# Optimization experiments

Hardware: AMD Instinct MI355X
Metric: run time of the kernel (lower is better)

The kernel has to match this reference:

```python
"""Hybrid streaming-encoder layer: parallel multi-scale causal pooling mixer and chunked gated linear attention (GLA), both Mamba-style SiLU-gated, merged by per-channel sigmoid gates (Griffin-style), with adaLN conditioning and RMSNorm.

Inputs:  x (BATCH, SEQ, D_MODEL) float32, c (BATCH, D_MODEL) float32, per-layer parameters stacked over DEPTH.
Output:  y (BATCH, SEQ, D_MODEL).
"""
import jax, jax.numpy as jnp
from jax import lax
import numpy as np

D_MODEL = 1024
BATCH = 8
SEQ = 4096
DEPTH = 1

CHUNK = 64
EPS = 1e-6

POOL_WIDTH = D_MODEL
POOL_WINDOWS = (2, 4, 8, 16)
POOL_GROUPS = len(POOL_WINDOWS)
POOL_GROUP_DIM = POOL_WIDTH // POOL_GROUPS

GLA_HEADS = 4
GLA_KEY_DIM = D_MODEL // 2
GLA_VAL_DIM = D_MODEL
GLA_HEAD_K = GLA_KEY_DIM // GLA_HEADS
GLA_HEAD_V = GLA_VAL_DIM // GLA_HEADS
GLA_GATE_RANK = 16
GLA_GATE_NORMALIZER = 16.0

SPLITS = (
    POOL_WIDTH,
    POOL_WIDTH,
    GLA_KEY_DIM,
    GLA_KEY_DIM,
    GLA_VAL_DIM,
    GLA_VAL_DIM,
    GLA_GATE_RANK,
    D_MODEL,
    D_MODEL,
)
IN_WIDTH = sum(SPLITS)
SPLIT_POINTS = tuple(int(v) for v in np.cumsum(SPLITS)[:-1])


def rmsnorm(x, gain):
    xf = x.astype(jnp.float32)
    y = xf * lax.rsqrt(jnp.mean(xf * xf, axis=-1, keepdims=True) + EPS)
    return (y * gain.astype(jnp.float32)).astype(x.dtype)


def causal_multiscale_pool(u):
    """u: (B,S,POOL_WIDTH) -> trailing-window mean minus token, (B,S,G,Cg)."""
    B, S, _ = u.shape
    ug = u.reshape(B, S, POOL_GROUPS, POOL_GROUP_DIM).astype(jnp.float32)
    cs = jnp.cumsum(ug, axis=1)
    t = jnp.arange(1, S + 1, dtype=jnp.float32)
    outs = []
    for gi, w in enumerate(POOL_WINDOWS):
        csg = cs[:, :, gi]
        prev = jnp.pad(csg, ((0, 0), (w, 0), (0, 0)))[:, :S]
        cnt = jnp.minimum(t, float(w))[None, :, None]
        outs.append((csg - prev) / cnt)
    mean = jnp.stack(outs, axis=2)
    return (mean - ug).astype(u.dtype)


def gla_chunked(q, k, v, log_a):
    """Causal GLA. q,k,log_a: (B,S,H,dk); v: (B,S,H,dv) -> (B,S,H,dv).
    S_t = diag(a_t) S_{t-1} + k_t^T v_t ; o_t = q_t S_t, computed chunkwise."""
    B, S, H, dk = q.shape
    dv = v.shape[-1]
    N = S // CHUNK

    def to_chunks(t):
        return t.reshape(B, N, CHUNK, H, -1).transpose(0, 3, 1, 2, 4)

    qc = to_chunks(q.astype(jnp.float32)) * (dk ** -0.5)
    kc = to_chunks(k.astype(jnp.float32))
    vc = to_chunks(v.astype(jnp.float32))
    gc = to_chunks(log_a.astype(jnp.float32))
    b = jnp.cumsum(gc, axis=3)
    b_last = b[:, :, :, -1:, :]
    q_dec = qc * jnp.exp(b)
    k_inv = kc * jnp.exp(-b)
    k_to_end = kc * jnp.exp(b_last - b)
    decay_chunk = jnp.exp(b_last[:, :, :, 0, :])

    mask = jnp.tril(jnp.ones((CHUNK, CHUNK), dtype=bool))
    scores = jnp.einsum('bhnid,bhnjd->bhnij', q_dec, k_inv)
    scores = jnp.where(mask, scores, 0.0)
    o_intra = jnp.einsum('bhnij,bhnjv->bhniv', scores, vc)

    def step(state, inp):
        q_n, k_n, v_n, dec_n = inp
        o_n = jnp.einsum('bhid,bhdv->bhiv', q_n, state)
        state = state * dec_n[..., None] + jnp.einsum('bhjd,bhjv->bhdv', k_n, v_n)
        return state, o_n

    xs = (q_dec.transpose(2, 0, 1, 3, 4), k_to_end.transpose(2, 0, 1, 3, 4),
          vc.transpose(2, 0, 1, 3, 4), decay_chunk.transpose(2, 0, 1, 3))
    s0 = jnp.zeros((B, H, dk, dv), jnp.float32)
    _, o_inter = lax.scan(step, s0, xs)
    o = o_intra + o_inter.transpose(1, 2, 0, 3, 4)
    return o.transpose(0, 2, 3, 1, 4).reshape(B, S, H, dv).astype(q.dtype)


def hybrid_layer(x, c, g_norm, w_ada, b_ada, w_in, w_pool_group, pool_scale,
                 w_alpha_up, b_alpha, g_gla_head, w_pool_out, w_gla_out, w_out):
    B, S, D = x.shape
    mod = jax.nn.silu(c) @ w_ada + b_ada
    shift, scale, gate = jnp.split(mod, 3, axis=-1)
    h = rmsnorm(x, g_norm) * (1.0 + scale[:, None]) + shift[:, None]

    z = h @ w_in
    (pv, pg, q, k, v, gg, a_low, mg_pool, mg_gla) = jnp.split(z, SPLIT_POINTS, axis=-1)

    pooled = causal_multiscale_pool(pv)
    mixed = jnp.einsum('bsgc,gcd->bsgd', pooled, w_pool_group).reshape(B, S, POOL_WIDTH)
    y_pool = mixed * pool_scale * jax.nn.silu(pg)

    log_a = jax.nn.log_sigmoid((a_low @ w_alpha_up + b_alpha).astype(jnp.float32)) / GLA_GATE_NORMALIZER
    o = gla_chunked(q.reshape(B, S, GLA_HEADS, GLA_HEAD_K),
                    k.reshape(B, S, GLA_HEADS, GLA_HEAD_K),
                    v.reshape(B, S, GLA_HEADS, GLA_HEAD_V),
                    log_a.reshape(B, S, GLA_HEADS, GLA_HEAD_K))
    o = rmsnorm(o, g_gla_head).reshape(B, S, GLA_VAL_DIM)
    y_gla = o * jax.nn.silu(gg)

    merged = (jax.nn.sigmoid(mg_pool) * (y_pool @ w_pool_out)
              + jax.nn.sigmoid(mg_gla) * (y_gla @ w_gla_out))
    out = merged @ w_out
    return x + gate[:, None] * out


def setup_inputs(seed: int = 0) -> dict:
    key = jax.random.key(seed)
    ks = jax.random.split(key, 16)
    D = D_MODEL
    f32 = jnp.float32
    nrm = lambda k, shape, s: (jax.random.normal(k, shape, f32) * s)
    return {
        "x": nrm(ks[0], (BATCH, SEQ, D), 1.0),
        "c": nrm(ks[1], (BATCH, D), 1.0),
        "g_norm": 1.0 + nrm(ks[2], (DEPTH, D), 0.02),
        "w_ada": nrm(ks[3], (DEPTH, D, 3 * D), 0.5 * D ** -0.5),
        "b_ada": nrm(ks[4], (DEPTH, 3 * D), 0.02),
        "w_in": nrm(ks[5], (DEPTH, D, IN_WIDTH), D ** -0.5),
        "w_pool_group": nrm(ks[6], (DEPTH, POOL_GROUPS, POOL_GROUP_DIM, POOL_GROUP_DIM), POOL_GROUP_DIM ** -0.5),
        "pool_scale": 1.0 + nrm(ks[7], (DEPTH, POOL_WIDTH), 0.1),
        "w_alpha_up": nrm(ks[8], (DEPTH, GLA_GATE_RANK, GLA_KEY_DIM), GLA_GATE_RANK ** -0.5),
        "b_alpha": nrm(ks[9], (DEPTH, GLA_KEY_DIM), 0.1),
        "g_gla_head": 1.0 + nrm(ks[10], (DEPTH, GLA_HEAD_V), 0.02),
        "w_pool_out": nrm(ks[11], (DEPTH, POOL_WIDTH, D), POOL_WIDTH ** -0.5),
        "w_gla_out": nrm(ks[12], (DEPTH, GLA_VAL_DIM, D), GLA_VAL_DIM ** -0.5),
        "w_out": nrm(ks[13], (DEPTH, D, D), D ** -0.5),
        "g_final": 1.0 + nrm(ks[14], (D,), 0.02),
    }


def reference(x, c, g_norm, w_ada, b_ada, w_in, w_pool_group, pool_scale,
              w_alpha_up, b_alpha, g_gla_head, w_pool_out, w_gla_out, w_out, g_final):
    h = x
    for l in range(DEPTH):
        h = hybrid_layer(h, c, g_norm[l], w_ada[l], b_ada[l], w_in[l], w_pool_group[l],
                         pool_scale[l], w_alpha_up[l], b_alpha[l], g_gla_head[l],
                         w_pool_out[l], w_gla_out[l], w_out[l])
    return rmsnorm(h, g_final)
```

## Files before the change

### kernel.hip

```cpp
#include <hip/hip_runtime.h>
#include <hip/hip_cooperative_groups.h>
#include <cstdio>
namespace cg = cooperative_groups;

#define LAS __attribute__((address_space(3)))
typedef unsigned short bf16_t;
typedef short bf16x8 __attribute__((ext_vector_type(8)));
typedef float f32x4 __attribute__((ext_vector_type(4)));
typedef unsigned u32x4 __attribute__((ext_vector_type(4)));
typedef unsigned u32x2 __attribute__((ext_vector_type(2)));

constexpr int DM = 1024, NB = 8, SEQ = 4096, MTOK = NB * SEQ;
constexpr int INW = 7184, ZN = 7168, ZLD = 7168;
constexpr int ZC_PV = 0, ZC_SPG = 1024, ZC_Q = 2048, ZC_K = 2560, ZC_V = 3072, ZC_SGG = 4096, ZC_SMP = 5120, ZC_SMG = 6144;
constexpr int ZC_YPOOL = 0, ZC_MERGED = 1024, ZC_POOLED = 2048, ZC_T = 2048, ZC_YGLA = 4096;
constexpr float EPSV = 1e-6f;
constexpr size_t WS_Z = 0;
constexpr size_t WS_WINT = WS_Z + (size_t)MTOK * ZLD * 2;
constexpr size_t WS_WPGT = WS_WINT + (size_t)ZN * 1024 * 2;
constexpr size_t WS_WPOT = WS_WPGT + (size_t)1024 * 256 * 2;
constexpr size_t WS_WGOT = WS_WPOT + (size_t)1024 * 1024 * 2;
constexpr size_t WS_WOT = WS_WGOT + (size_t)1024 * 1024 * 2;
constexpr size_t WS_MOD = WS_WOT + (size_t)1024 * 1024 * 2;
constexpr size_t WS_ALOW = WS_MOD + (size_t)8 * 3072 * 4;
// ... 148 lines not shown

struct EpiZ {
    static constexpr bool PERM = true;
    bf16_t* Z;
    template <int ACT> __device__ __forceinline__ void run(const AccT& acc, const pg8::Unit& u, int, int, int, int) const {
        const int t_ = fresh_tid(), l_ = t_ & 63, w_ = __builtin_amdgcn_readfirstlane(t_ >> 6), wr = w_ >> 2, wc = w_ & 3, fr = l_ & 15, fq = l_ >> 4;
        const int row0 = u.pm * 256 + wr * 64 + fr, col0 = u.pn * 256 + wc * 32 + 8 * fq;
#pragma unroll
        for (int ai = 0; ai < 2; ++ai)
#pragma unroll
            for (int m = 0; m < 4; ++m) { bf16_t* rowp = Z + (size_t)(row0 + ai * 128 + m * 16) * ZLD + col0;
#pragma unroll
                for (int bj = 0; bj < 2; ++bj) { f32x4 v0 = acc[ai][bj][m][0], v1 = acc[ai][bj][m][1];
                    if (ACT == 1) {
#pragma unroll
                        for (int j = 0; j < 4; ++j) { v0[j] = silu_f(v0[j]); v1[j] = silu_f(v1[j]); } }
                    if (ACT == 2) {
#pragma unroll
                        for (int j = 0; j < 4; ++j) { v0[j] = sigmoid_f(v0[j]); v1[j] = sigmoid_f(v1[j]); } }
                    *(u32x4*)(rowp + bj * 128) = pack8(v0, v1); } }
    }
    __device__ __forceinline__ void operator()(const AccT& acc, const pg8::Unit& u, int wr, int wc, int fr, int fq) const {
        const int pn = u.pn;
        if ((pn >= 4 && pn < 8) || (pn >= 16 && pn < 20)) run<1>(acc, u, wr, wc, fr, fq);
        else if (pn >= 20) run<2>(acc, u, wr, wc, fr, fq);
        else run<0>(acc, u, wr, wc, fr, fq);
    }
};
struct EpiPool {
    static constexpr bool PERM = true;
    bf16_t* Z; const float* pool_scale;
    __device__ __forceinline__ void operator()(const AccT& acc, const pg8::Unit& u, int, int, int, int) const {
        const int t_ = fresh_tid(), l_ = t_ & 63, w_ = __builtin_amdgcn_readfirstlane(t_ >> 6), wr = w_ >> 2, wc = w_ & 3, fr = l_ & 15, fq = l_ >> 4;
        const int row0 = u.pm * 256 + wr * 64 + fr, col0 = u.pn * 256 + wc * 32 + 8 * fq;
#pragma unroll
        for (int bj = 0; bj < 2; ++bj) { const f32x4 s0 = *(const f32x4*)(pool_scale + col0 + bj * 128), s1 = *(const f32x4*)(pool_scale + col0 + bj * 128 + 4);
#pragma unroll
            for (int ai = 0; ai < 2; ++ai)
#pragma unroll
                for (int m = 0; m < 4; ++m) { bf16_t* rowp = Z + (size_t)(row0 + ai * 128 + m * 16) * ZLD + col0 + bj * 128;
                    f32x4 g0, g1; unpack8(*(const u32x4*)(rowp + ZC_SPG), g0, g1);
                    *(u32x4*)(rowp + ZC_YPOOL) = pack8(acc[ai][bj][m][0] * s0 * g0, acc[ai][bj][m][1] * s1 * g1);
                    if (m & 1) asm volatile("" ::: "memory"); } }
    }
};
struct EpiT {
    static constexpr bool PERM = true;
    bf16_t* Z;
    __device__ __forceinline__ void operator()(const AccT& acc, const pg8::Unit& u, int, int, int, int) const {
        const int t_ = fresh_tid(), l_ = t_ & 63, w_ = __builtin_amdgcn_readfirstlane(t_ >> 6), wr = w_ >> 2, wc = w_ & 3, fr = l_ & 15, fq = l_ >> 4;
        const int row0 = u.pm * 256 + wr * 64 + fr, col0 = u.pn * 256 + wc * 32 + 8 * fq;
#pragma unroll
        for (int ai = 0; ai < 2; ++ai)
#pragma unroll
            for (int m = 0; m < 4; ++m)
#pragma unroll
                for (int bj = 0; bj < 2; ++bj) { bf16_t* rowp = Z + (size_t)(row0 + ai * 128 + m * 16) * ZLD + col0 + bj * 128;
                    f32x4 g0, g1; unpack8(*(const u32x4*)(rowp + ZC_SMP), g0, g1);
                    *(u32x4*)(rowp + ZC_T) = pack8(acc[ai][bj][m][0] * g0, acc[ai][bj][m][1] * g1);
                    if (bj) asm volatile("" ::: "memory"); }
    }
};
struct EpiMerge {
    static constexpr bool PERM = true;
    bf16_t* Z;
    __device__ __forceinline__ void operator()(const AccT& acc, const pg8::Unit& u, int, int, int, int) const {
        const int t_ = fresh_tid(), l_ = t_ & 63, w_ = __builtin_amdgcn_readfirstlane(t_ >> 6), wr = w_ >> 2, wc = w_ & 3, fr = l_ & 15, fq = l_ >> 4;
        const int row0 = u.pm * 256 + wr * 64 + fr, col0 = u.pn * 256 + wc * 32 + 8 * fq;
#pragma unroll
        for (int ai = 0; ai < 2; ++ai)
#pragma unroll
            for (int m = 0; m < 4; ++m)
#pragma unroll
                for (int bj = 0; bj < 2; ++bj) { bf16_t* rowp = Z + (size_t)(row0 + ai * 128 + m * 16) * ZLD + col0 + bj * 128;
                    f32x4 g0, g1, t0, t1; unpack8(*(const u32x4*)(rowp + ZC_SMG), g0, g1); unpack8(*(const u32x4*)(rowp + ZC_T), t0, t1);
                    *(u32x4*)(rowp + ZC_MERGED) = pack8(t0 + acc[ai][bj][m][0] * g0, t1 + acc[ai][bj][m][1] * g1);
                    if (bj) asm volatile("" ::: "memory"); }
    }
};
struct EpiU {
    static constexpr bool PERM = true;
    bf16_t* Z;
    __device__ __forceinline__ void operator()(const AccT& acc, const pg8::Unit& u, int, int, int, int) const {
        const int t_ = fresh_tid(), l_ = t_ & 63, w_ = __builtin_amdgcn_readfirstlane(t_ >> 6), wr = w_ >> 2, wc = w_ & 3, fr = l_ & 15, fq = l_ >> 4;
        const int row0 = u.pm * 256 + wr * 64 + fr, col0 = u.pn * 256 + wc * 32 + 8 * fq;
#pragma unroll
        for (int ai = 0; ai < 2; ++ai)
#pragma unroll
            for (int m = 0; m < 4; ++m)
#pragma unroll
                for (int bj = 0; bj < 2; ++bj)
                    *(u32x4*)(Z + (size_t)(row0 + ai * 128 + m * 16) * ZLD + col0 + bj * 128 + ZC_T) = pack8(acc[ai][bj][m][0], acc[ai][bj][m][1]);
    }
};

__device__ __forceinline__ void tr_item(const float* W, int ldw, int K, bf16_t* WT, int row_off, float* scr, int kb, int nb, int lane) {
    const int k0 = 64 * kb, n0 = 32 * nb;
#pragma unroll 8
    for (int i = 0; i < 32; ++i) { const int kk = 2 * i + (lane >> 5); scr[kk * 33 + (lane & 31)] = W[(size_t)(k0 + kk) * ldw + n0 + (lane & 31)]; }
    LDS_WAIT();
    const int c = lane & 7;
#pragma unroll
    for (int j = 0; j < 4; ++j) { const int n = (lane >> 3) + 8 * j; const float* s = scr + (8 * c) * 33 + n;
        u32x4 o; o.x = cvt_pk_bf16(s[0 * 33], s[1 * 33]); o.y = cvt_pk_bf16(s[2 * 33], s[3 * 33]); o.z = cvt_pk_bf16(s[4 * 33], s[5 * 33]); o.w = cvt_pk_bf16(s[6 * 33], s[7 * 33]);
        *(u32x4*)(WT + (size_t)(row_off + n0 + n) * K + k0 + 8 * c) = o; }
    LDS_WAIT();
}
__device__ __forceinline__ void phase0(const Params& p, unsigned char* shm) {
    const int tid = fresh_tid(), lane = tid & 63, wave = __builtin_amdgcn_readfirstlane(tid >> 6);
    float* mod = (float*)(p.ws + WS_MOD);
    if (blockIdx.x < 192) {
        float* sc = (float*)shm; float* red = (float*)(shm + 32768);
        for (int i = tid; i < 8192; i += 512) sc[i] = silu_f(p.c[i]);
        __syncthreads();
        const int col = tid & 15, ks = tid >> 4, n = blockIdx.x * 16 + col;
        float a[8];
#pragma unroll
        for (int b = 0; b < 8; ++b) a[b] = 0.f;
#pragma unroll 4
        for (int kk = 0; kk < 32; ++kk) { const int k = ks * 32 + kk; const float w = p.w_ada[(size_t)k * 3072 + n];
#pragma unroll
            for (int b = 0; b < 8; ++b) a[b] += sc[b * 1024 + k] * w; }
#pragma unroll
        for (int b = 0; b < 8; ++b) red[(ks * 8 + b) * 16 + col] = a[b];
        __syncthreads();
        if (tid < 128) { const int b = tid >> 4, cc = tid & 15, nn = blockIdx.x * 16 + cc; float s = p.b_ada[nn];
            for (int k2 = 0; k2 < 32; ++k2) s += red[(k2 * 8 + b) * 16 + cc];
            mod[b * 3072 + nn] = s; }
        __syncthreads();
    }
    float* scr = (float*)(shm + wave * 8448);
    const int gw = blockIdx.x * 8 + wave, NGW = gridDim.x * 8;
    bf16_t* WinT = (bf16_t*)(p.ws + WS_WINT); bf16_t* WpgT = (bf16_t*)(p.ws + WS_WPGT);
    bf16_t* WpoT = (bf16_t*)(p.ws + WS_WPOT); bf16_t* WgoT = (bf16_t*)(p.ws + WS_WGOT); bf16_t* WoT = (bf16_t*)(p.ws + WS_WOT);
    constexpr int I1 = 16 * 160, I2 = 16 * 64, I3 = 4 * 4 * 8, I4 = 16 * 32;
    for (int it = gw; it < I1 + I2 + I3 + 3 * I4; it += NGW) {
        int r = it;
        if (r < I1) { tr_item(p.w_in, INW, 1024, WinT, 0, scr, r / 160, r % 160, lane); continue; } r -= I1;
        if (r < I2) { tr_item(p.w_in + 5136, INW, 1024, WinT, 5120, scr, r / 64, r % 64, lane); continue; } r -= I2;
        if (r < I3) { const int g = r >> 5, q = r & 31; tr_item(p.w_pg + (size_t)g * 65536, 256, 256, WpgT, g * 256, scr, q >> 3, q & 7, lane); continue; } r -= I3;
        if (r < I4) { tr_item(p.w_po, 1024, 1024, WpoT, 0, scr, r >> 5, r & 31, lane); continue; } r -= I4;
        if (r < I4) { tr_item(p.w_go, 1024, 1024, WgoT, 0, scr, r >> 5, r & 31, lane); continue; } r -= I4;
        tr_item(p.w_out, 1024, 1024, WoT, 0, scr, r >> 5, r & 31, lane);
    }
}

__device__ __forceinline__ void phase1(const Params& p, unsigned char* shm, int vid) {
    const int tid = fresh_tid(), lane = tid & 63, wave = __builtin_amdgcn_readfirstlane(tid >> 6);
    float* WA = (float*)shm;
    for (int i = tid; i < 16384; i += 512) { const int k = i >> 4, r = i & 15; WA[(((k & 3) << 8) + (k >> 2)) * 16 + r] = p.w_in[(size_t)k * INW + 5120 + r]; }
    __syncthreads();
    const float* mod = (const float*)(p.ws + WS_MOD);
    bf16_t* H = (bf16_t*)((unsigned char*)p.out + DO_H); float* ALOW = (float*)(p.ws + WS_ALOW);
    for (int kr = 0; kr < 16; ++kr) {
        const int row = (vid & 7) * SEQ + (vid >> 3) * 8 + wave + 256 * kr;
        const int b = row >> 12;
        const f32x4* xr = (const f32x4*)(p.x + (size_t)row * DM) + lane;
        f32x4 v[4]; float s = 0.f;
#pragma unroll
        for (int j = 0; j < 4; ++j) { v[j] = xr[64 * j]; s += (v[j][0] * v[j][0] + v[j][1] * v[j][1]) + (v[j][2] * v[j][2] + v[j][3] * v[j][3]); }
        const float rstd = 1.0f / sqrtf(wave_sum(s) * (1.f / DM) + EPSV);
        float acc[16];
#pragma unroll
        for (int r = 0; r < 16; ++r) acc[r] = 0.f;
#pragma unroll
        for (int j = 0; j < 4; ++j) { const int k = 4 * lane + 256 * j;
            const f32x4 g4 = *(const f32x4*)(p.g_norm + k), sh = *(const f32x4*)(mod + b * 3072 + k), sc = *(const f32x4*)(mod + b * 3072 + 1024 + k);
            const f32x4 h = v[j] * rstd * g4 * (sc + 1.0f) + sh;
            u32x2 w; w.x = cvt_pk_bf16(h[0], h[1]); w.y = cvt_pk_bf16(h[2], h[3]);
            *(u32x2*)(H + (size_t)row * DM + k) = w;
#pragma unroll
            for (int e = 0; e < 4; ++e) { const f32x4* wp = (const f32x4*)(WA + (e * 256 + lane + 64 * j) * 16);
#pragma unroll
                for (int q = 0; q < 4; ++q) { const f32x4 wv = wp[q];
                    acc[4 * q + 0] += h[e] * wv[0]; acc[4 * q + 1] += h[e] * wv[1]; acc[4 * q + 2] += h[e] * wv[2]; acc[4 * q + 3] += h[e] * wv[3]; }
                asm volatile("" ::: "memory"); } }
        float outv = 0.f;
#pragma unroll
        for (int r = 0; r < 16; ++r) { const float t = wave_sum(acc[r]); if (lane == r) outv = t; }
        if (lane < 16) ALOW[(size_t)row * 16 + lane] = outv;
    }
}

constexpr int QP = 136;
__device__ __forceinline__ void phase3(const Params& p, unsigned char* shm, int vid) {
    const int tid = fresh_tid(), lane = tid & 63, wave = __builtin_amdgcn_readfirstlane(tid >> 6);
    bf16_t* qd_s = (bf16_t*)shm; bf16_t* ki_s = (bf16_t*)(shm + 64 * QP * 2);
    float* al_s = (float*)(shm + 2 * 64 * QP * 2); float* gsum = al_s + 1024;
    const bf16_t* Z = (const bf16_t*)(p.ws + WS_Z); const float* ALOW = (const float*)(p.ws + WS_ALOW);
    bf16_t* QD = (bf16_t*)((unsigned char*)p.out + DO_QD); bf16_t* KET = (bf16_t*)((unsigned char*)p.out + DO_KET);
    bf16_t* PG = (bf16_t*)(p.ws + WS_PG); float* DEC = (float*)(p.ws + WS_DEC);
    const int d = tid & 127, tg = tid >> 7;
    for (int ku = 0; ku < 8; ++ku) {
        const int u = (vid & 7) * 256 + (vid >> 3) + 32 * ku;
        const int bh = u >> 6, n = u & 63, b = bh >> 2, h = bh & 3; const int row0 = b * SEQ + n * 64;
        if (tid < 256) *(f32x4*)(al_s + tid * 4) = *(const f32x4*)(ALOW + (size_t)row0 * 16 + tid * 4);
        float wup[16];
#pragma unroll
        for (int r = 0; r < 16; ++r) wup[r] = p.w_up[r * 512 + h * 128 + d];
        const float ba = p.b_alpha[h * 128 + d];
        __syncthreads();
        float bl[16]; float run = 0.f;
#pragma unroll
        for (int i = 0; i < 16; ++i) { const float* al = al_s + (tg * 16 + i) * 16; float xg = ba;
#pragma unroll
            for (int r = 0; r < 16; ++r) xg += al[r] * wup[r];
            const float ls = fminf(xg, 0.f) - __logf(1.0f + __expf(-fabsf(xg)));
            run += ls * 0.0625f; bl[i] = run; }
        gsum[tg * 128 + d] = run;
        __syncthreads();
        float prefix = 0.f, total = 0.f;
#pragma unroll
        for (int g2 = 0; g2 < 4; ++g2) { const float gs = gsum[g2 * 128 + d]; total += gs; if (g2 < tg) prefix += gs; }
        float kev[16];
#pragma unroll
        for (int i = 0; i < 16; ++i) { const int t = tg * 16 + i; const float bb = bl[i] + prefix;
            const float q = bf1(Z[(size_t)(row0 + t) * ZLD + ZC_Q + h * 128 + d]), k = bf1(Z[(size_t)(row0 + t) * ZLD + ZC_K + h * 128 + d]);
            const float qdv = q * 0.08838834764831845f * __expf(bb), kiv = k * __expf(-bb); kev[i] = k * __expf(total - bb);
            const unsigned pk = cvt_pk_bf16(qdv, kiv);
            qd_s[t * QP + d] = (bf16_t)(pk & 0xffffu); ki_s[t * QP + d] = (bf16_t)(pk >> 16); }
        { u32x4 w0, w1;
          w0.x = cvt_pk_bf16(kev[0], kev[1]); w0.y = cvt_pk_bf16(kev[2], kev[3]); w0.z = cvt_pk_bf16(kev[4], kev[5]); w0.w = cvt_pk_bf16(kev[6], kev[7]);
          w1.x = cvt_pk_bf16(kev[8], kev[9]); w1.y = cvt_pk_bf16(kev[10], kev[11]); w1.z = cvt_pk_bf16(kev[12], kev[13]); w1.w = cvt_pk_bf16(kev[14], kev[15]);
          bf16_t* kp = KET + ((((size_t)u * 8 + (d >> 4)) * 2 + (tg >> 1)) * 64 + (tg & 1) * 32 + (d & 15)) * 8; *(u32x4*)kp = w0; *(u32x4*)(kp + 128) = w1; }
        if (tg == 0) DEC[u * 128 + d] = __expf(total);
        __syncthreads();
        const int it = wave >> 1, fr = lane & 15, fq = lane >> 4;
        bf16x8 aq[4];
#pragma unroll
        for (int kk = 0; kk < 4; ++kk) aq[kk] = *(const bf16x8*)(qd_s + (it * 16 + fr) * QP + kk * 32 + fq * 8);
        if ((wave & 1) == 0) {
#pragma unroll
            for (int kk = 0; kk < 4; ++kk) *(bf16x8*)(QD + ((((size_t)u * 4 + it) * 4 + kk) * 64 + lane) * 8) = aq[kk]; }
#pragma unroll
        for (int j2 = 0; j2 < 2; ++j2) { const int jt = (wave & 1) * 2 + j2; f32x4 acc = (f32x4){0.f, 0.f, 0.f, 0.f};
            if (jt <= it) {
#pragma unroll
                for (int kk = 0; kk < 4; ++kk) { const bf16x8 bk = *(const bf16x8*)(ki_s + (jt * 16 + fr) * QP + kk * 32 + fq * 8);
                    acc = __builtin_amdgcn_mfma_f32_16x16x32_bf16(bk, aq[kk], acc, 0, 0, 0); } }
            const int i = it * 16 + fr, j0 = jt * 16 + fq * 4;
#pragma unroll
            for (int e = 0; e < 4; ++e) if (j0 + e > i) acc[e] = 0.f;
            u32x2 w; w.x = cvt_pk_bf16(acc[0], acc[1]); w.y = cvt_pk_bf16(acc[2], acc[3]);
            *(u32x2*)(PG + ((((size_t)u * 4 + it) * 2 + (jt >> 1)) * 64 + ((jt & 1) * 2 + (fq >> 1)) * 16 + fr) * 8 + (fq & 1) * 4) = w; }
        __syncthreads();
    }
}

constexpr int VP = 72, SP = 136;
struct ScanRegs { bf16x8 Pf[2], Qf[4], Kf[2]; f32x4 decv; u32x2 vv; };
__device__ __forceinline__ void scan_load(ScanRegs& r, const bf16_t* PG, const bf16_t* QD, const bf16_t* KET, const float* DEC, const bf16_t* Z,
                                          int u, int row0, int h, int s, int it, int dt, int fr, int fq, int vj, int vc) {
#pragma unroll
    for (int kk = 0; kk < 2; ++kk) r.Pf[kk] = *(const bf16x8*)(PG + ((((size_t)u * 4 + it) * 2 + kk) * 64 + fq * 16 + fr) * 8);
#pragma unroll
    for (int kk = 0; kk < 4; ++kk) r.Qf[kk] = *(const bf16x8*)(QD + ((((size_t)u * 4 + it) * 4 + kk) * 64 + fq * 16 + fr) * 8);
#pragma unroll
    for (int kk = 0; kk < 2; ++kk) r.Kf[kk] = *(const bf16x8*)(KET + ((((size_t)u * 8 + dt) * 2 + kk) * 64 + fq * 16 + fr) * 8);
    r.decv = *(const f32x4*)(DEC + u * 128 + dt * 16 + fq * 4);
    r.vv = *(const u32x2*)(Z + (size_t)(row0 + vj) * ZLD + ZC_V + h * 256 + s * 32 + vc);
}
__device__ __forceinline__ void scan_step(const ScanRegs& r, f32x4 (&sacc)[2], bf16_t* vT, bf16_t* ST, bf16_t* O, int buf, int row0, int h, int s,
                                          int it, int ct, int dt, int fr, int fq, int vj, int vc) {
    bf16_t* vb = vT + buf * 32 * VP;
    vb[(vc + 0) * VP + vj] = (bf16_t)(r.vv.x & 0xffffu); vb[(vc + 1) * VP + vj] = (bf16_t)(r.vv.x >> 16);
    vb[(vc + 2) * VP + vj] = (bf16_t)(r.vv.y & 0xffffu); vb[(vc + 3) * VP + vj] = (bf16_t)(r.vv.y >> 16);
    __syncthreads();
    bf16x8 Vf[2][2], Vo[2], Sf[4];
#pragma unroll
    for (int c2 = 0; c2 < 2; ++c2)
#pragma unroll
        for (int kk = 0; kk < 2; ++kk) Vf[c2][kk] = *(const bf16x8*)(vb + (c2 * 16 + fr) * VP + kk * 32 + fq * 8);
#pragma unroll
    for (int kk = 0; kk < 2; ++kk) Vo[kk] = *(const bf16x8*)(vb + (ct * 16 + fr) * VP + kk * 32 + fq * 8);
    const bf16_t* sb = ST + buf * 32 * SP;
#pragma unroll
    for (int kk = 0; kk < 4; ++kk) Sf[kk] = *(const bf16x8*)(sb + (ct * 16 + fr) * SP + kk * 32 + fq * 8);
    f32x4 oacc = (f32x4){0.f, 0.f, 0.f, 0.f};
#pragma unroll
    for (int kk = 0; kk < 2; ++kk) oacc = __builtin_amdgcn_mfma_f32_16x16x32_bf16(Vo[kk], r.Pf[kk], oacc, 0, 0, 0);
#pragma unroll
    for (int kk = 0; kk < 4; ++kk) oacc = __builtin_amdgcn_mfma_f32_16x16x32_bf16(Sf[kk], r.Qf[kk], oacc, 0, 0, 0);
    { u32x2 w; w.x = cvt_pk_bf16(oacc[0], oacc[1]); w.y = cvt_pk_bf16(oacc[2], oacc[3]);
      *(u32x2*)(O + (size_t)(row0 + it * 16 + fr) * 1024 + h * 256 + s * 32 + ct * 16 + fq * 4) = w; }
    bf16_t* sn = ST + (buf ^ 1) * 32 * SP;
#pragma unroll
    for (int c2 = 0; c2 < 2; ++c2) { sacc[c2] = sacc[c2] * r.decv;
#pragma unroll
        for (int kk = 0; kk < 2; ++kk) sacc[c2] = __builtin_amdgcn_mfma_f32_16x16x32_bf16(r.Kf[kk], Vf[c2][kk], sacc[c2], 0, 0, 0);
        u32x2 w; w.x = cvt_pk_bf16(sacc[c2][0], sacc[c2][1]); w.y = cvt_pk_bf16(sacc[c2][2], sacc[c2][3]);
        *(u32x2*)(sn + (c2 * 16 + fr) * SP + dt * 16 + fq * 4) = w; }
}
__device__ __forceinline__ void phase4(const Params& p, unsigned char* shm, int vid) {
    const int tid = fresh_tid(), lane = tid & 63, wave = __builtin_amdgcn_readfirstlane(tid >> 6);
    bf16_t* vT = (bf16_t*)shm;
    bf16_t* ST = (bf16_t*)(shm + 2 * 32 * VP * 2);
    bf16_t* Z = (bf16_t*)(p.ws + WS_Z);
    const bf16_t* QD = (const bf16_t*)((unsigned char*)p.out + DO_QD); const bf16_t* KET = (const bf16_t*)((unsigned char*)p.out + DO_KET);
    const bf16_t* PG = (const bf16_t*)(p.ws + WS_PG); const float* DEC = (const float*)(p.ws + WS_DEC);
    bf16_t* O = (bf16_t*)((unsigned char*)p.out + DO_O);
    const int fr = lane & 15, fq = lane >> 4, it = wave >> 1, ct = wave & 1, dt = wave;
    {
        const int b = vid & 7, h = vid >> 6, s = (vid >> 3) & 7, bh = b * 4 + h;
        for (int i = tid; i < 32 * SP; i += 512) ST[i] = 0;
        f32x4 sacc[2]; sacc[0] = (f32x4){0.f, 0.f, 0.f, 0.f}; sacc[1] = sacc[0];
        const int vj = tid >> 3, vc = (tid & 7) * 4;
        const int u0 = bh * 64, r0 = b * SEQ;
        ScanRegs r0s, r1s, r2s, r3s;
#define SCAN_LD(R, N) do { const int n_ = (N) < 64 ? (N) : 63; scan_load(R, PG, QD, KET, DEC, Z, u0 + n_, r0 + n_ * 64, h, s, it, dt, fr, fq, vj, vc); } while (0)
#define SCAN_ST(R, N) scan_step(R, sacc, vT, ST, O, (N) & 1, r0 + (N) * 64, h, s, it, ct, dt, fr, fq, vj, vc)
        SCAN_LD(r0s, 0); SCAN_LD(r1s, 1); SCAN_LD(r2s, 2);
        for (int n = 0; n < 64; n += 4) {
            SCAN_LD(r3s, n + 3); SCAN_ST(r0s, n);
            SCAN_LD(r0s, n + 4); SCAN_ST(r1s, n + 1);
            SCAN_LD(r1s, n + 5); SCAN_ST(r2s, n + 2);
            SCAN_LD(r2s, n + 6); SCAN_ST(r3s, n + 3);
        }
#undef SCAN_LD
#undef SCAN_ST
        __syncthreads();
    }
    {
        const int item = (vid >> 3) * 512 + tid;
        const int cv = item & 127, b = vid & 7, t0 = (item >> 7) * 32, c = cv * 8, w = 2 << (cv >> 5);
        const bf16_t* src = Z + (size_t)b * SEQ * ZLD + ZC_PV + c; bf16_t* dst = Z + (size_t)b * SEQ * ZLD + ZC_POOLED + c;
        f32x4 s0 = (f32x4){0.f, 0.f, 0.f, 0.f}, s1 = s0;
        for (int j = 1; j <= w; ++j) { const int t = t0 - j; if (t >= 0) { f32x4 a0, a1; unpack8(*(const u32x4*)(src + (size_t)t * ZLD), a0, a1); s0 += a0; s1 += a1; } }
        for (int tb = t0; tb < t0 + 32; tb += 8) {
            u32x4 cur[8], old[8];
#pragma unroll
            for (int e = 0; e < 8; ++e) { cur[e] = *(const u32x4*)(src + (size_t)(tb + e) * ZLD);
                const int to = tb + e - w; old[e] = *(const u32x4*)(src + (size_t)(to >= 0 ? to : 0) * ZLD); }
#pragma unroll
            for (int e = 0; e < 8; ++e) { const int t = tb + e;
                f32x4 c0, c1; unpack8(cur[e], c0, c1); s0 += c0; s1 += c1;
                if (t - w >= 0) { f32x4 a0, a1; unpack8(old[e], a0, a1); s0 -= a0; s1 -= a1; }
                const float inv = 1.0f / (float)((t + 1 < w) ? (t + 1) : w);
                *(u32x4*)(dst + (size_t)t * ZLD) = pack8(s0 * inv - c0, s1 * inv - c1); }
        }
    }
}

__device__ __forceinline__ void phase5a(const Params& p, int vid) {
    const int tid = fresh_tid(), lane = tid & 63, wave = __builtin_amdgcn_readfirstlane(tid >> 6);
    bf16_t* Z = (bf16_t*)(p.ws + WS_Z); const bf16_t* O = (const bf16_t*)((unsigned char*)p.out + DO_O);
    for (int kr = 0; kr < 16; ++kr) {
        const int row = (vid & 7) * SEQ + (vid >> 3) * 8 + wave + 256 * kr;
#pragma unroll
        for (int j = 0; j < 2; ++j) { const int c = 8 * lane + 512 * j;
            f32x4 o0, o1; unpack8(*(const u32x4*)(O + (size_t)row * 1024 + c), o0, o1);
            float ss = (o0[0] * o0[0] + o0[1] * o0[1]) + (o0[2] * o0[2] + o0[3] * o0[3]) + (o1[0] * o1[0] + o1[1] * o1[1]) + (o1[2] * o1[2] + o1[3] * o1[3]);
#pragma unroll
            for (int of = 1; of < 32; of <<= 1) ss += __shfl_xor(ss, of);
            const float rstd = 1.0f / sqrtf(ss * (1.f / 256.f) + EPSV);
            const f32x4 g0 = *(const f32x4*)(p.g_gla + (c & 255)), g1 = *(const f32x4*)(p.g_gla + (c & 255) + 4);
            bf16_t* zp = Z + (size_t)row * ZLD + ZC_SGG + c;
            f32x4 s0, s1; unpack8(*(const u32x4*)zp, s0, s1);
            *(u32x4*)zp = pack8(o0 * rstd * g0 * s0, o1 * rstd * g1 * s1); }
    }
}
__device__ __forceinline__ void phase8(const Params& p, int vid) {
    const int tid = fresh_tid(), lane = tid & 63, wave = __builtin_amdgcn_readfirstlane(tid >> 6);
    const bf16_t* Z = (const bf16_t*)(p.ws + WS_Z); const float* gate = (const float*)(p.ws + WS_MOD) + (size_t)(vid & 7) * 3072 + 2048;
    f32x4 gt[4], gf[4];
#pragma unroll
    for (int j = 0; j < 4; ++j) { gt[j] = *(const f32x4*)(gate + 4 * lane + 256 * j); gf[j] = *(const f32x4*)(p.g_final + 4 * lane + 256 * j); }
    for (int kr = 0; kr < 16; kr += 2) {
        const int rowa = (vid & 7) * SEQ + (vid >> 3) * 8 + wave + 256 * kr, rowb = rowa + 256;
        f32x4 xa[4], xb[4]; u32x2 ua[4], ub[4];
#pragma unroll
        for (int j = 0; j < 4; ++j) { xa[j] = *(const f32x4*)(p.x + (size_t)rowa * DM + 4 * lane + 256 * j); xb[j] = *(const f32x4*)(p.x + (size_t)rowb * DM + 4 * lane + 256 * j);
            ua[j] = *(const u32x2*)(Z + (size_t)rowa * ZLD + ZC_T + 4 * lane + 256 * j); ub[j] = *(const u32x2*)(Z + (size_t)rowb * ZLD + ZC_T + 4 * lane + 256 * j); }
        float sa = 0.f, sb = 0.f;
#pragma unroll
        for (int j = 0; j < 4; ++j) {
            xa[j] += gt[j] * (f32x4){bf_lo(ua[j].x), bf_hi(ua[j].x), bf_lo(ua[j].y), bf_hi(ua[j].y)};
            xb[j] += gt[j] * (f32x4){bf_lo(ub[j].x), bf_hi(ub[j].x), bf_lo(ub[j].y), bf_hi(ub[j].y)};
            sa += (xa[j][0] * xa[j][0] + xa[j][1] * xa[j][1]) + (xa[j][2] * xa[j][2] + xa[j][3] * xa[j][3]);
            sb += (xb[j][0] * xb[j][0] + xb[j][1] * xb[j][1]) + (xb[j][2] * xb[j][2] + xb[j][3] * xb[j][3]); }
        const float ra = 1.0f / sqrtf(wave_sum(sa) * (1.f / DM) + EPSV), rb = 1.0f / sqrtf(wave_sum(sb) * (1.f / DM) + EPSV);
#pragma unroll
        for (int j = 0; j < 4; ++j) { *(f32x4*)(p.out + (size_t)rowa * DM + 4 * lane + 256 * j) = xa[j] * ra * gf[j];
                                      *(f32x4*)(p.out + (size_t)rowb * DM + 4 * lane + 256 * j) = xb[j] * rb * gf[j]; }
    }
}

#define GRID_SEAM() do { __builtin_amdgcn_fence(__ATOMIC_RELEASE, "agent"); asm volatile("s_waitcnt vmcnt(0) lgkmcnt(0)" ::: "memory"); __syncthreads(); \
    bar_epoch += 1u; \
    if (threadIdx.x == 0) { __hip_atomic_fetch_add(bar_ctr, 1u, __ATOMIC_RELEASE, __HIP_MEMORY_SCOPE_AGENT); \
        const unsigned target_ = bar_epoch * gridDim.x; \
        while (__hip_atomic_load(bar_ctr, __ATOMIC_RELAXED, __HIP_MEMORY_SCOPE_AGENT) < target_) __builtin_amdgcn_s_sleep(2); \
        __builtin_amdgcn_fence(__ATOMIC_ACQUIRE, "agent"); } \
    __syncthreads(); __builtin_amdgcn_fence(__ATOMIC_ACQUIRE, "agent"); asm volatile("s_waitcnt vmcnt(0)" ::: "memory"); } while (0)
#define XCD_SEAM() do { asm volatile("s_waitcnt vmcnt(0) lgkmcnt(0)" ::: "memory"); __syncthreads(); \
    x_epoch += 1u; \
    if (threadIdx.x == 0) { __hip_atomic_fetch_add(x_ctr, 1u, __ATOMIC_RELAXED, __HIP_MEMORY_SCOPE_AGENT); \
        const unsigned target_ = x_epoch * 32u; \
        while (__hip_atomic_load(x_ctr, __ATOMIC_RELAXED, __HIP_MEMORY_SCOPE_AGENT) < target_) __builtin_amdgcn_s_sleep(1); \
        __builtin_amdgcn_fence(__ATOMIC_ACQUIRE, "agent"); asm volatile("s_waitcnt vmcnt(0)" ::: "memory"); } \
    __syncthreads(); } while (0)
#define SEAM() do { if (affine) XCD_SEAM(); else GRID_SEAM(); } while (0)
__global__ void __launch_bounds__(512, 2) hybrid_fwd(Params p) {
    extern __shared__ __attribute__((aligned(16))) unsigned char shm[];
    cg::grid_group grid = cg::this_grid();
    const int tid0 = threadIdx.x;
    LAS unsigned char* lds = (LAS unsigned char*)shm;
    bf16_t* Z = (bf16_t*)(p.ws + WS_Z);
    const int G = gridDim.x;
    unsigned* bar_ctr = (unsigned*)(p.ws + WS_BAR); unsigned bar_epoch = 0u;
    unsigned* census = bar_ctr + 16;
    if (tid0 == 0) { const unsigned xcc = (unsigned)__builtin_amdgcn_s_getreg((3 << 11) | 20) & 0xFu;
        const unsigned ord = __hip_atomic_fetch_add(census + (xcc & 7u), 1u, __ATOMIC_RELAXED, __HIP_MEMORY_SCOPE_AGENT);
        ((unsigned*)shm)[0] = xcc & 7u; ((unsigned*)shm)[1] = ord; }
    __syncthreads();
    const unsigned my_xcc = (unsigned)__builtin_amdgcn_readfirstlane((int)((unsigned*)shm)[0]), my_ord = (unsigned)__builtin_amdgcn_readfirstlane((int)((unsigned*)shm)[1]);
    __syncthreads();
    grid.sync();

    phase0(p, shm);
    GRID_SEAM();
    bool affine; int vid;
    {
        unsigned cnt[8];
#pragma unroll
        for (int x = 0; x < 8; ++x) cnt[x] = __hip_atomic_load(census + x, __ATOMIC_RELAXED, __HIP_MEMORY_SCOPE_AGENT);
        if (my_ord < 32u) vid = (int)(my_ord * 8u + my_xcc);
        else { unsigned k = my_ord - 32u;
#pragma unroll
            for (int x = 0; x < 8; ++x) if ((unsigned)x < my_xcc && cnt[x] > 32u) k += cnt[x] - 32u;
            vid = -1;
#pragma unroll
            for (int x = 0; x < 8; ++x) { const unsigned holes = cnt[x] < 32u ? 32u - cnt[x] : 0u;
                if (vid < 0) { if (k < holes) vid = (int)((cnt[x] + k) * 8u + (unsigned)x); else k -= holes; } }
            if (vid < 0) vid = (int)blockIdx.x; }
        vid = __builtin_amdgcn_readfirstlane(vid);
        bool a = (G == 256);
#pragma unroll
        for (int x = 0; x < 8; ++x) a = a && (cnt[x] == 32u);
        affine = a;
    }
    unsigned* x_ctr = bar_ctr + 64 * (1 + (vid & 7)); unsigned x_epoch = 0u;
    const int cid = vid;
    phase1(p, shm, vid);
    SEAM();
    {
        pg8::Gemm g{(const bf16_t*)((unsigned char*)p.out + DO_H), (const bf16_t*)(p.ws + WS_WINT), 1024, 1024, 1024, 0};
        pg8::StaticOrder S; S.init(MTOK, ZN, G, cid); EpiZ E{Z};
        pg8::gemm_phase<EpiZ>(lds, g, S, E);
#ifdef DBL_G1
        pg8::gemm_phase<EpiZ>(lds, g, S, E);
#endif
    }
    SEAM();
    phase3(p, shm, vid);
#ifdef DBL_P3
    __syncthreads(); phase3(p, shm, vid);
#endif
    SEAM();
    phase4(p, shm, vid);
#ifdef DBL_P4
    __syncthreads(); phase4(p, shm, vid);
#endif
    SEAM();
    phase5a(p, vid);
    {
        pg8::Gemm g{Z + ZC_POOLED, (const bf16_t*)(p.ws + WS_WPGT), ZLD, 256, 256, 512};
        pg8::StaticOrder S; S.init(MTOK, 1024, G, cid); EpiPool E{Z, p.pool_scale};
        pg8::gemm_phase<EpiPool>(lds, g, S, E);
    }
    SEAM();
    {
        pg8::Gemm g3{Z + ZC_YPOOL, (const bf16_t*)(p.ws + WS_WPOT), ZLD, 1024, 1024, 0};
        pg8::StaticOrder S; S.init(MTOK, 1024, G, cid); EpiT E3{Z};
        pg8::gemm_phase<EpiT>(lds, g3, S, E3);
        pg8::Gemm g4{Z + ZC_YGLA, (const bf16_t*)(p.ws + WS_WGOT), ZLD, 1024, 1024, 0};
        EpiMerge E4{Z};
        pg8::gemm_phase<EpiMerge>(lds, g4, S, E4);
#ifdef DBL_P6
        pg8::gemm_phase<EpiT>(lds, g3, S, E3);
        pg8::gemm_phase<EpiMerge>(lds, g4, S, E4);
#endif
    }
    SEAM();
    {
        pg8::Gemm g{Z + ZC_MERGED, (const bf16_t*)(p.ws + WS_WOT), ZLD, 1024, 1024, 0};
        pg8::StaticOrder S; S.init(MTOK, 1024, G, cid); EpiU E{Z};
        pg8::gemm_phase<EpiU>(lds, g, S, E);
    }
    SEAM();
    phase8(p, vid);
}

extern "C" void kernel_launch(void* const* d_in, const int* in_sizes, int n_in, void* d_out, int out_size, void* d_ws, size_t ws_size, hipStream_t stream) {
    static int grid_blocks = 0;
    if (grid_blocks == 0) {
        if (ws_size < WS_END) { fprintf(stderr, "kernel_launch: workspace too small (%zu < %zu)\n", ws_size, (size_t)WS_END); grid_blocks = -1; return; }
        int dev = 0, cus = 0, per_cu = 0;
        hipGetDevice(&dev);
        hipDeviceGetAttribute(&cus, hipDeviceAttributeMultiprocessorCount, dev);
        if (hipFuncSetAttribute((const void*)hybrid_fwd, hipFuncAttributeMaxDynamicSharedMemorySize, LDS_BYTES) != hipSuccess) { fprintf(stderr, "kernel_launch: hipFuncSetAttribute failed\n"); grid_blocks = -1; return; }
        hipOccupancyMaxActiveBlocksPerMultiprocessor(&per_cu, (const void*)hybrid_fwd, 512, LDS_BYTES);
        if (per_cu < 1) per_cu = 1;
        grid_blocks = cus * per_cu;
        if (grid_blocks != 256) { fprintf(stderr, "kernel_launch: built for a 256-workgroup resident grid, got %d\n", grid_blocks); if (grid_blocks > 256) grid_blocks = 256; }
        (void)hipGetLastError();
    }
    if (grid_blocks < 0) return;
    Params p{};
    p.x = (const float*)d_in[0]; p.c = (const float*)d_in[1]; p.g_norm = (const float*)d_in[2]; p.w_ada = (const float*)d_in[3]; p.b_ada = (const float*)d_in[4];
    p.w_in = (const float*)d_in[5]; p.w_pg = (const float*)d_in[6]; p.pool_scale = (const float*)d_in[7]; p.w_up = (const float*)d_in[8]; p.b_alpha = (const float*)d_in[9];
    p.g_gla = (const float*)d_in[10]; p.w_po = (const float*)d_in[11]; p.w_go = (const float*)d_in[12]; p.w_out = (const float*)d_in[13]; p.g_final = (const float*)d_in[14];
    p.out = (float*)d_out; p.ws = (unsigned char*)d_ws;
    (void)hipMemsetAsync((unsigned char*)d_ws + WS_BAR, 0, 4096, stream);
    void* args[] = {&p};
    hipError_t e = hipLaunchCooperativeKernel((const void*)hybrid_fwd, dim3(grid_blocks), dim3(512), args, LDS_BYTES, stream);
    if (e != hipSuccess) fprintf(stderr, "cooperative launch failed: %s (grid %d)\n", hipGetErrorString(e), grid_blocks);
}
```

Before: 1.265 ms.

## Batch row loads, use transposed shuffle reduction, and merge initial grid barriers

```diff
diff --git a/kernel.hip b/kernel.hip
--- a/kernel.hip
+++ b/kernel.hip
@@ -324,33 +324,49 @@
     __syncthreads();
     const float* mod = (const float*)(p.ws + WS_MOD);
     bf16_t* H = (bf16_t*)((unsigned char*)p.out + DO_H); float* ALOW = (float*)(p.ws + WS_ALOW);
-    for (int kr = 0; kr < 16; ++kr) {
-        const int row = (vid & 7) * SEQ + (vid >> 3) * 8 + wave + 256 * kr;
-        const int b = row >> 12;
-        const f32x4* xr = (const f32x4*)(p.x + (size_t)row * DM) + lane;
-        f32x4 v[4]; float s = 0.f;
-#pragma unroll
-        for (int j = 0; j < 4; ++j) { v[j] = xr[64 * j]; s += (v[j][0] * v[j][0] + v[j][1] * v[j][1]) + (v[j][2] * v[j][2] + v[j][3] * v[j][3]); }
-        const float rstd = 1.0f / sqrtf(wave_sum(s) * (1.f / DM) + EPSV);
-        float acc[16];
-#pragma unroll
-        for (int r = 0; r < 16; ++r) acc[r] = 0.f;
-#pragma unroll
-        for (int j = 0; j < 4; ++j) { const int k = 4 * lane + 256 * j;
-            const f32x4 g4 = *(const f32x4*)(p.g_norm + k), sh = *(const f32x4*)(mod + b * 3072 + k), sc = *(const f32x4*)(mod + b * 3072 + 1024 + k);
-            const f32x4 h = v[j] * rstd * g4 * (sc + 1.0f) + sh;
-            u32x2 w; w.x = cvt_pk_bf16(h[0], h[1]); w.y = cvt_pk_bf16(h[2], h[3]);
-            *(u32x2*)(H + (size_t)row * DM + k) = w;
-#pragma unroll
-            for (int e = 0; e < 4; ++e) { const f32x4* wp = (const f32x4*)(WA + (e * 256 + lane + 64 * j) * 16);
-#pragma unroll
-                for (int q = 0; q < 4; ++q) { const f32x4 wv = wp[q];
-                    acc[4 * q + 0] += h[e] * wv[0]; acc[4 * q + 1] += h[e] * wv[1]; acc[4 * q + 2] += h[e] * wv[2]; acc[4 * q + 3] += h[e] * wv[3]; }
-                asm volatile("" ::: "memory"); } }
-        float outv = 0.f;
-#pragma unroll
-        for (int r = 0; r < 16; ++r) { const float t = wave_sum(acc[r]); if (lane == r) outv = t; }
-        if (lane < 16) ALOW[(size_t)row * 16 + lane] = outv;
+    const int b = vid & 7;
+    for (int kr = 0; kr < 16; kr += 2) {
+        const int row0 = b * SEQ + (vid >> 3) * 8 + wave + 256 * kr;
+        f32x4 v[2][4]; float ssq[2];
+#pragma unroll
+        for (int q = 0; q < 2; ++q) { const f32x4* xr = (const f32x4*)(p.x + (size_t)(row0 + 256 * q) * DM) + lane;
+#pragma unroll
+            for (int j = 0; j < 4; ++j) v[q][j] = xr[64 * j]; }
+#pragma unroll
+        for (int q = 0; q < 2; ++q) { float s_ = 0.f;
+#pragma unroll
+            for (int j = 0; j < 4; ++j) s_ += (v[q][j][0] * v[q][j][0] + v[q][j][1] * v[q][j][1]) + (v[q][j][2] * v[q][j][2] + v[q][j][3] * v[q][j][3]);
+            ssq[q] = s_; }
+        ssq[0] = wave_sum(ssq[0]); ssq[1] = wave_sum(ssq[1]);
+#pragma unroll
+        for (int q = 0; q < 2; ++q) { const int row = row0 + 256 * q;
+            const float rstd = 1.0f / sqrtf(ssq[q] * (1.f / DM) + EPSV);
+            float acc[16];
+#pragma unroll
+            for (int r = 0; r < 16; ++r) acc[r] = 0.f;
+#pragma unroll
+            for (int j = 0; j < 4; ++j) { const int k = 4 * lane + 256 * j;
+                const f32x4 g4 = *(const f32x4*)(p.g_norm + k), sh = *(const f32x4*)(mod + b * 3072 + k), sc = *(const f32x4*)(mod + b * 3072 + 1024 + k);
+                const f32x4 h = v[q][j] * rstd * g4 * (sc + 1.0f) + sh;
+                u32x2 w; w.x = cvt_pk_bf16(h[0], h[1]); w.y = cvt_pk_bf16(h[2], h[3]);
+                *(u32x2*)(H + (size_t)row * DM + k) = w;
+#pragma unroll
+                for (int e = 0; e < 4; ++e) { const f32x4* wp = (const f32x4*)(WA + (e * 256 + lane + 64 * j) * 16);
+#pragma unroll
+                    for (int q4 = 0; q4 < 4; ++q4) { const f32x4 wv = wp[q4];
+                        acc[4 * q4 + 0] += h[e] * wv[0]; acc[4 * q4 + 1] += h[e] * wv[1]; acc[4 * q4 + 2] += h[e] * wv[2]; acc[4 * q4 + 3] += h[e] * wv[3]; }
+                    asm volatile("" ::: "memory"); } }
+            float a8[8], a4[4], a2[2], a1;
+#pragma unroll
+            for (int r = 0; r < 8; ++r) { const bool hi = lane & 32; const float snd = hi ? acc[r] : acc[r + 8], kp = hi ? acc[r + 8] : acc[r]; a8[r] = kp + __shfl_xor(snd, 32); }
+#pragma unroll
+            for (int r = 0; r < 4; ++r) { const bool hi = lane & 16; const float snd = hi ? a8[r] : a8[r + 4], kp = hi ? a8[r + 4] : a8[r]; a4[r] = kp + __shfl_xor(snd, 16); }
+#pragma unroll
+            for (int r = 0; r < 2; ++r) { const bool hi = lane & 8; const float snd = hi ? a4[r] : a4[r + 2], kp = hi ? a4[r + 2] : a4[r]; a2[r] = kp + __shfl_xor(snd, 8); }
+            { const bool hi = lane & 4; const float snd = hi ? a2[0] : a2[1], kp = hi ? a2[1] : a2[0]; a1 = kp + __shfl_xor(snd, 4); }
+            a1 += __shfl_xor(a1, 2); a1 += __shfl_xor(a1, 1);
+            const int rk = ((lane >> 5) & 1) * 8 + ((lane >> 4) & 1) * 4 + ((lane >> 3) & 1) * 2 + ((lane >> 2) & 1);
+            if ((lane & 3) == 0) ALOW[(size_t)row * 16 + rk] = a1; }
     }
 }
 
@@ -516,19 +532,20 @@
 __device__ __forceinline__ void phase5a(const Params& p, int vid) {
     const int tid = fresh_tid(), lane = tid & 63, wave = __builtin_amdgcn_readfirstlane(tid >> 6);
     bf16_t* Z = (bf16_t*)(p.ws + WS_Z); const bf16_t* O = (const bf16_t*)((unsigned char*)p.out + DO_O);
-    for (int kr = 0; kr < 16; ++kr) {
-        const int row = (vid & 7) * SEQ + (vid >> 3) * 8 + wave + 256 * kr;
-#pragma unroll
-        for (int j = 0; j < 2; ++j) { const int c = 8 * lane + 512 * j;
-            f32x4 o0, o1; unpack8(*(const u32x4*)(O + (size_t)row * 1024 + c), o0, o1);
+    const f32x4 g0 = *(const f32x4*)(p.g_gla + ((8 * lane) & 255)), g1 = *(const f32x4*)(p.g_gla + ((8 * lane) & 255) + 4);
+    for (int kr = 0; kr < 16; kr += 2) {
+        u32x4 ov[4], sv[4];
+#pragma unroll
+        for (int q = 0; q < 4; ++q) { const int row = (vid & 7) * SEQ + (vid >> 3) * 8 + wave + 256 * (kr + (q >> 1)), c = 8 * lane + 512 * (q & 1);
+            ov[q] = *(const u32x4*)(O + (size_t)row * 1024 + c); sv[q] = *(const u32x4*)(Z + (size_t)row * ZLD + ZC_SGG + c); }
+#pragma unroll
+        for (int q = 0; q < 4; ++q) { const int row = (vid & 7) * SEQ + (vid >> 3) * 8 + wave + 256 * (kr + (q >> 1)), c = 8 * lane + 512 * (q & 1);
+            f32x4 o0, o1, s0, s1; unpack8(ov[q], o0, o1); unpack8(sv[q], s0, s1);
             float ss = (o0[0] * o0[0] + o0[1] * o0[1]) + (o0[2] * o0[2] + o0[3] * o0[3]) + (o1[0] * o1[0] + o1[1] * o1[1]) + (o1[2] * o1[2] + o1[3] * o1[3]);
 #pragma unroll
             for (int of = 1; of < 32; of <<= 1) ss += __shfl_xor(ss, of);
             const float rstd = 1.0f / sqrtf(ss * (1.f / 256.f) + EPSV);
-            const f32x4 g0 = *(const f32x4*)(p.g_gla + (c & 255)), g1 = *(const f32x4*)(p.g_gla + (c & 255) + 4);
-            bf16_t* zp = Z + (size_t)row * ZLD + ZC_SGG + c;
-            f32x4 s0, s1; unpack8(*(const u32x4*)zp, s0, s1);
-            *(u32x4*)zp = pack8(o0 * rstd * g0 * s0, o1 * rstd * g1 * s1); }
+            *(u32x4*)(Z + (size_t)row * ZLD + ZC_SGG + c) = pack8(o0 * rstd * g0 * s0, o1 * rstd * g1 * s1); }
     }
 }
 __device__ __forceinline__ void phase8(const Params& p, int vid) {
@@ -587,10 +604,10 @@
     __syncthreads();
     const unsigned my_xcc = (unsigned)__builtin_amdgcn_readfirstlane((int)((unsigned*)shm)[0]), my_ord = (unsigned)__builtin_amdgcn_readfirstlane((int)((unsigned*)shm)[1]);
     __syncthreads();
+
+    phase0(p, shm);
+    asm volatile("s_waitcnt vmcnt(0) lgkmcnt(0)" ::: "memory");
     grid.sync();
-
-    phase0(p, shm);
-    GRID_SEAM();
     bool affine; int vid;
     {
         unsigned cnt[8];
```

New measurement: 1.154 ms. -8.8%, faster.
